# Kernel tuning notes

Hardware: AMD Instinct MI355X
Metric: run time of the kernel (lower is better)

Reference implementation:

```python
"""Hybrid bidirectional encoder block (Hymba-style parallel head groups).

Each layer: RMSNorm -> ONE combined input projection whose columns are split
between (A) differential-attention heads with symmetric ALiBi and (B) a
bidirectional RG-LRU (Griffin) recurrent branch with a centred width-4
depthwise conv and a GeLU gate -> concat of both groups -> ONE output
projection -> residual; then RMSNorm -> SwiGLU FFN -> residual. One final RMSNorm.

Inputs : x_prompt (BATCH, SEQ, D_MODEL), x_sample (DEC_BATCH, DEC_SEQ, D_MODEL),
         per-layer weights stacked on a leading DEPTH axis.
Outputs: (y_prompt (BATCH, SEQ, D_MODEL), y_sample (DEC_BATCH, DEC_SEQ, D_MODEL)).
"""
import math
import jax, jax.numpy as jnp
from jax import lax

D_MODEL = 1024
BATCH = 16
SEQ = 2048
DEPTH = 1
DEC_BATCH = 8
DEC_SEQ = 4096

MIX_WIDTH = D_MODEL
ATT_WIDTH = MIX_WIDTH // 2
LRU_WIDTH = MIX_WIDTH - ATT_WIDTH
N_ATT_HEADS = 4
HEAD_DV = ATT_WIDTH // N_ATT_HEADS
HEAD_DK = HEAD_DV // 2
QK_WIDTH = N_ATT_HEADS * 2 * HEAD_DK
N_LRU_BLOCKS = 8
LRU_BLOCK = LRU_WIDTH // N_LRU_BLOCKS
CONV_W = 4
CONV_PAD_L = 2
RG_C = 8.0
D_FF = ((8 * D_MODEL // 3 + 255) // 256) * 256
IN_WIDTH = 2 * QK_WIDTH + ATT_WIDTH + 2 * LRU_WIDTH
Q_BLOCK = 128
NORM_EPS = 1e-6


def rmsnorm(x, g):
    xf = x.astype(jnp.float32)
    y = xf * lax.rsqrt(jnp.mean(xf * xf, axis=-1, keepdims=True) + NORM_EPS)
    return (y * g.astype(jnp.float32)).astype(x.dtype)


def alibi_slopes(n):
    return jnp.asarray([2.0 ** (-8.0 * (h + 1) / n) for h in range(n)], dtype=jnp.float32)


def diff_attention(q, k, v, lam):
    """q, k: (B,S,H,2,DK); v: (B,S,H,DV); lam: scalar. Bidirectional, ALiBi."""
    B, S = q.shape[0], q.shape[1]
    nb = S // Q_BLOCK
    scale = 1.0 / math.sqrt(HEAD_DK)
    slopes = alibi_slopes(N_ATT_HEADS)
    qb = q.reshape(B, nb, Q_BLOCK, N_ATT_HEADS, 2, HEAD_DK).transpose(1, 0, 2, 3, 4, 5)
    starts = jnp.arange(nb, dtype=jnp.int32) * Q_BLOCK
    kpos = jnp.arange(S, dtype=jnp.int32)

    def block(args):
        qblk, start = args
        s = jnp.einsum('bqhmd,bkhmd->bhmqk', qblk, k,
                       preferred_element_type=jnp.float32) * scale
        qpos = start + jnp.arange(Q_BLOCK, dtype=jnp.int32)
        dist = jnp.abs(qpos[:, None] - kpos[None, :]).astype(jnp.float32)
        s = s - slopes[None, :, None, None, None] * dist[None, None, None]
        p = jax.nn.softmax(s, axis=-1)
        w = p[:, :, 0] - lam * p[:, :, 1]
        return jnp.einsum('bhqk,bkhd->bqhd', w.astype(v.dtype), v)

    o = lax.map(block, (qb, starts))
    return o.transpose(1, 0, 2, 3, 4).reshape(B, S, N_ATT_HEADS, HEAD_DV)


def centred_dwconv(x, w, b):
    """x: (B,S,C); w: (CONV_W,C); output t sees x[t-2..t+1]."""
    S = x.shape[1]
    xp = jnp.pad(x, ((0, 0), (CONV_PAD_L, CONV_W - 1 - CONV_PAD_L), (0, 0)))
    out = xp[:, 0:S] * w[0]
    for j in range(1, CONV_W):
        out = out + xp[:, j:j + S] * w[j]
    return out + b


def _lin_combine(left, right):
    a1, b1 = left
    a2, b2 = right
    return a1 * a2, a2 * b1 + b2


def rg_lru(x, w_r, b_r, w_i, b_i, lam, reverse):
    """x: (B,S,W). h_t = a_t*h_{t-1} + sqrt(1-a_t^2)*(i_t*x_t), one direction."""
    B, S, W = x.shape
    xf = x.astype(jnp.float32)
    xb = xf.reshape(B, S, N_LRU_BLOCKS, LRU_BLOCK)
    r = jax.nn.sigmoid(jnp.einsum('bsnc,ncd->bsnd', xb, w_r.astype(jnp.float32)).reshape(B, S, W)
                       + b_r.astype(jnp.float32))
    i = jax.nn.sigmoid(jnp.einsum('bsnc,ncd->bsnd', xb, w_i.astype(jnp.float32)).reshape(B, S, W)
                       + b_i.astype(jnp.float32))
    log_a = -RG_C * r * jax.nn.softplus(-lam.astype(jnp.float32))
    a = jnp.exp(log_a)
    mult = jnp.sqrt(jnp.maximum(-jnp.expm1(2.0 * log_a), 1e-12))
    bterm = mult * (i * xf)
    _, h = lax.associative_scan(_lin_combine, (a, bterm), axis=1, reverse=reverse)
    return h


def encoder_layer(x, layer, norm_mix, w_in, conv_w, conv_b, w_rg, b_rg, w_ig, b_ig,
                  lru_lambda, lambda_q1, lambda_k1, lambda_q2, lambda_k2, subln_g,
                  w_out, norm_ffn, w_gate, w_up, w_down):
    B, S, _ = x.shape
    lam_init = 0.8 - 0.6 * math.exp(-0.3 * layer)
    h = rmsnorm(x, norm_mix)
    proj = h @ w_in
    q, k, v, xr, gate = jnp.split(
        proj, [QK_WIDTH, 2 * QK_WIDTH, 2 * QK_WIDTH + ATT_WIDTH,
               2 * QK_WIDTH + ATT_WIDTH + LRU_WIDTH], axis=-1)
    q = q.reshape(B, S, N_ATT_HEADS, 2, HEAD_DK)
    k = k.reshape(B, S, N_ATT_HEADS, 2, HEAD_DK)
    v = v.reshape(B, S, N_ATT_HEADS, HEAD_DV)
    f32 = jnp.float32
    lam = (jnp.exp(jnp.sum(lambda_q1.astype(f32) * lambda_k1.astype(f32)))
           - jnp.exp(jnp.sum(lambda_q2.astype(f32) * lambda_k2.astype(f32))) + lam_init)
    o = diff_attention(q, k, v, lam)
    o = rmsnorm(o, subln_g) * (1.0 - lam_init)
    o = o.reshape(B, S, ATT_WIDTH)
    xc = centred_dwconv(xr, conv_w, conv_b)
    hl = (rg_lru(xc, w_rg[0], b_rg[0], w_ig[0], b_ig[0], lru_lambda[0], False)
          + rg_lru(xc, w_rg[1], b_rg[1], w_ig[1], b_ig[1], lru_lambda[1], True))
    y_lru = hl.astype(x.dtype) * jax.nn.gelu(gate)
    x = x + jnp.concatenate([o.astype(x.dtype), y_lru], axis=-1) @ w_out
    h2 = rmsnorm(x, norm_ffn)
    x = x + (jax.nn.silu(h2 @ w_gate) * (h2 @ w_up)) @ w_down
    return x


def run_trunk(x, norm_mix, w_in, conv_w, conv_b, w_rg, b_rg, w_ig, b_ig, lru_lambda,
              lambda_q1, lambda_k1, lambda_q2, lambda_k2, subln_g, w_out, norm_ffn,
              w_gate, w_up, w_down, norm_final):
    for l in range(DEPTH):
        x = encoder_layer(x, l, norm_mix[l], w_in[l], conv_w[l], conv_b[l], w_rg[l], b_rg[l],
                          w_ig[l], b_ig[l], lru_lambda[l], lambda_q1[l], lambda_k1[l],
                          lambda_q2[l], lambda_k2[l], subln_g[l], w_out[l], norm_ffn[l],
                          w_gate[l], w_up[l], w_down[l])
    return rmsnorm(x, norm_final)


def setup_inputs(seed: int = 0) -> dict:
    key = jax.random.key(seed)
    ks = jax.random.split(key, 24)
    f32 = jnp.float32
    nrm = lambda k, shape, s: jax.random.normal(k, shape, f32) * s
    a8 = jax.random.uniform(ks[12], (DEPTH, 2, LRU_WIDTH), f32, 0.9, 0.999)
    a = a8 ** (1.0 / RG_C)
    lru_lambda = jnp.log(a) - jnp.log1p(-a)
    return {
        "x_prompt": nrm(ks[0], (BATCH, SEQ, D_MODEL), 1.0),
        "x_sample": nrm(ks[1], (DEC_BATCH, DEC_SEQ, D_MODEL), 1.0),
        "norm_mix": 1.0 + nrm(ks[2], (DEPTH, D_MODEL), 0.02),
        "w_in": nrm(ks[3], (DEPTH, D_MODEL, IN_WIDTH), D_MODEL ** -0.5),
        "conv_w": nrm(ks[4], (DEPTH, CONV_W, LRU_WIDTH), CONV_W ** -0.5),
        "conv_b": nrm(ks[5], (DEPTH, LRU_WIDTH), 0.02),
        "w_rg": nrm(ks[6], (DEPTH, 2, N_LRU_BLOCKS, LRU_BLOCK, LRU_BLOCK), LRU_BLOCK ** -0.5),
        "b_rg": nrm(ks[7], (DEPTH, 2, LRU_WIDTH), 0.02),
        "w_ig": nrm(ks[8], (DEPTH, 2, N_LRU_BLOCKS, LRU_BLOCK, LRU_BLOCK), LRU_BLOCK ** -0.5),
        "b_ig": nrm(ks[9], (DEPTH, 2, LRU_WIDTH), 0.02),
        "lru_lambda": lru_lambda,
        "lambda_q1": nrm(ks[10], (DEPTH, HEAD_DK), 0.1),
        "lambda_k1": nrm(ks[11], (DEPTH, HEAD_DK), 0.1),
        "lambda_q2": nrm(ks[13], (DEPTH, HEAD_DK), 0.1),
        "lambda_k2": nrm(ks[14], (DEPTH, HEAD_DK), 0.1),
        "subln_g": 1.0 + nrm(ks[15], (DEPTH, HEAD_DV), 0.02),
        "w_out": nrm(ks[16], (DEPTH, MIX_WIDTH, D_MODEL), MIX_WIDTH ** -0.5),
        "norm_ffn": 1.0 + nrm(ks[17], (DEPTH, D_MODEL), 0.02),
        "w_gate": nrm(ks[18], (DEPTH, D_MODEL, D_FF), D_MODEL ** -0.5),
        "w_up": nrm(ks[19], (DEPTH, D_MODEL, D_FF), D_MODEL ** -0.5),
        "w_down": nrm(ks[20], (DEPTH, D_FF, D_MODEL), D_FF ** -0.5),
        "norm_final": 1.0 + nrm(ks[21], (D_MODEL,), 0.02),
    }


def reference(x_prompt, x_sample, norm_mix, w_in, conv_w, conv_b, w_rg, b_rg, w_ig, b_ig,
              lru_lambda, lambda_q1, lambda_k1, lambda_q2, lambda_k2, subln_g, w_out,
              norm_ffn, w_gate, w_up, w_down, norm_final):
    y_prompt = run_trunk(x_prompt, norm_mix, w_in, conv_w, conv_b, w_rg, b_rg, w_ig, b_ig,
                         lru_lambda, lambda_q1, lambda_k1, lambda_q2, lambda_k2, subln_g,
                         w_out, norm_ffn, w_gate, w_up, w_down, norm_final)
    y_sample = run_trunk(x_sample, norm_mix, w_in, conv_w, conv_b, w_rg, b_rg, w_ig, b_ig,
                         lru_lambda, lambda_q1, lambda_k1, lambda_q2, lambda_k2, subln_g,
                         w_out, norm_ffn, w_gate, w_up, w_down, norm_final)
    return (y_prompt, y_sample)
```

## Files before the change

kernel.hip:

```cpp
#include <hip/hip_runtime.h>
#include <hip/hip_cooperative_groups.h>
#include <cstdio>
#include <cstdint>
namespace cg = cooperative_groups;

#define LAS __attribute__((address_space(3)))
typedef unsigned short bf16_t;
typedef short bf16x8 __attribute__((ext_vector_type(8)));
typedef short s16x4 __attribute__((ext_vector_type(4)));
typedef float f32x2 __attribute__((ext_vector_type(2)));
typedef float f32x4 __attribute__((ext_vector_type(4)));
typedef float f32x16 __attribute__((ext_vector_type(16)));
typedef unsigned u32x2 __attribute__((ext_vector_type(2)));
typedef unsigned u32x4 __attribute__((ext_vector_type(4)));

constexpr int DM = 1024, MTOK = 65536, NPROJ = 2560, DFF = 2816, NGU = 2 * DFF;
constexpr int PROMPT_ROWS = 32768, S_P = 2048, S_S = 4096;
constexpr int COL_Q = 0, COL_G = 512, COL_K = 1024, COL_V = 1536, COL_XR = 2048;
constexpr float EPS = 1e-6f;
constexpr float LOG2E = 1.4426950408889634f;
constexpr float QSCALE = 0.125f * LOG2E;
constexpr int NWAVES = 8, NTHREADS = 512;

constexpr size_t MiB = 1u << 20;
// ... 184 lines not shown
#undef PG8_WAIT_L
#undef PG8_BAR
#undef PG8_SCHED
}
}

namespace att {
constexpr int PITCH = NPROJ, QBLK = 32, KVBLK = 64;
constexpr int SHM_V = KVBLK * 128 * 2, SHM_K = KVBLK * 64 * 2, OFF_K = 2 * SHM_V, OFF_WS = OFF_K + 2 * SHM_K;
constexpr float THR = 8.f;
#define KSWZ64(row, cb) ((row) * 128 + ((cb) ^ ((((row) >> 1) & 7) << 4)))
#define SBAR() __builtin_amdgcn_sched_barrier(0)
__device__ __forceinline__ int crow(int r, int hi) { return (r & 3) + 8 * (r >> 2) + 4 * hi; }

__device__ __forceinline__ void partialSM(f32x16& p0, f32x16& p1, float& m_reg, float& alpha, float mp, float dj0) {
#pragma unroll
    for (int r = 0; r < 16; ++r) { const float c = (float)((r & 3) + 8 * (r >> 2));
        p0[r] = __builtin_fmaf(-mp, __builtin_fabsf(dj0 + c), p0[r]); p1[r] = __builtin_fmaf(-mp, __builtin_fabsf(dj0 + (c + 32.f)), p1[r]); }
    float pmax = p0[0];
#pragma unroll
    for (int r = 1; r < 16; ++r) pmax = fmaxf(pmax, p0[r]);
#pragma unroll
    for (int r = 0; r < 16; ++r) pmax = fmaxf(pmax, p1[r]);
    { auto rr = __builtin_amdgcn_permlane32_swap(__float_as_uint(pmax), __float_as_uint(pmax), false, false);
      pmax = fmaxf(__uint_as_float(rr[0]), __uint_as_float(rr[1])); }
    float mn;
    if (__builtin_expect(__all(pmax - m_reg <= THR), 1)) { mn = m_reg; alpha = 1.f; }
    else { mn = fmaxf(m_reg, pmax); alpha = __builtin_amdgcn_exp2f(m_reg - mn); m_reg = mn; }
#pragma unroll
    for (int r = 0; r < 16; ++r) { p0[r] -= mn; p1[r] -= mn; }
#pragma unroll
    for (int r = 0; r < 16; ++r) p0[r] = __builtin_amdgcn_exp2f(p0[r]);
}
__device__ __forceinline__ void finishSM(f32x16& p0, f32x16& p1, float alpha, float& l_reg, bf16x8& pa0, bf16x8& pa1, bf16x8& pa2, bf16x8& pa3) {
#pragma unroll
    for (int r = 0; r < 16; ++r) p1[r] = __builtin_amdgcn_exp2f(p1[r]);
    float ps = 0;
#pragma unroll
    for (int r = 0; r < 16; ++r) ps += p0[r];
#pragma unroll
    for (int r = 0; r < 16; ++r) ps += p1[r];
    { auto rr = __builtin_amdgcn_permlane32_swap(__float_as_uint(ps), __float_as_uint(ps), false, false);
      ps = __uint_as_float(rr[0]) + __uint_as_float(rr[1]); }
    l_reg = l_reg * alpha + ps;
#define PK4(P, BASE, OUT) do { unsigned a0 = cvt_pk_bf16(P[BASE + 0], P[BASE + 1]), a1 = cvt_pk_bf16(P[BASE + 2], P[BASE + 3]);   \
    unsigned b0 = cvt_pk_bf16(P[BASE + 4], P[BASE + 5]), b1 = cvt_pk_bf16(P[BASE + 6], P[BASE + 7]);                              \
    auto r0 = __builtin_amdgcn_permlane32_swap(a0, b0, false, false); auto r1 = __builtin_amdgcn_permlane32_swap(a1, b1, false, false); \
    u32x4 w = {r0[0], r1[0], r0[1], r1[1]}; OUT = *reinterpret_cast<bf16x8*>(&w); } while (0)
    PK4(p0, 0, pa0); PK4(p0, 8, pa1); PK4(p1, 0, pa2); PK4(p1, 8, pa3);
#undef PK4
}
__device__ __forceinline__ void qkt(f32x16& p0, f32x16& p1, const char* Ks, const bf16x8* qr, int r32, int hi) {
    p0 = f32x16{}; p1 = f32x16{};
#pragma unroll
    for (int d0 = 0; d0 < 4; ++d0) { const int cb = d0 * 32 + hi * 16;
        const bf16x8 b0 = *reinterpret_cast<const bf16x8*>(Ks + KSWZ64(r32, cb));
        const bf16x8 b1 = *reinterpret_cast<const bf16x8*>(Ks + KSWZ64(32 + r32, cb));
        p0 = __builtin_amdgcn_mfma_f32_32x32x16_bf16(b0, qr[d0], p0, 0, 0, 0);
        p1 = __builtin_amdgcn_mfma_f32_32x32x16_bf16(b1, qr[d0], p1, 0, 0, 0); }
}
__device__ __forceinline__ int v_st(int k, int c) { const int kk = (k & ~0xC) | ((k & 4) << 1) | ((k & 8) >> 1); return ((kk >> 3) * 4 + (c >> 5)) * 512 + ((kk & 7) * 32 + (c & 31)) * 2; }
__device__ __forceinline__ int v_rd_base(int lane) { return ((lane & 3) << 3) | (((lane >> 2) & 3) << 6) | (((lane >> 4) & 1) << 5) | (((lane >> 5) & 1) << 8); }
constexpr int v_rd_off(int d0, int ks, int half) { return d0 * 512 + ks * 4096 + half * 2048; }
template <int OFF> __device__ __forceinline__ s16x4 tr_read(int vb) {
    s16x4 r; asm volatile("ds_read_b64_tr_b16 %0, %1 offset:%2" : "=&v"(r) : "v"(vb), "i"(OFF) : "memory"); return r;
}
template <int D0> __device__ __forceinline__ void pv_one(f32x16& od, int vb, bf16x8 pa0, bf16x8 pa1, bf16x8 pa2, bf16x8 pa3) {
    const s16x4 l0 = tr_read<v_rd_off(D0, 0, 0)>(vb), h0 = tr_read<v_rd_off(D0, 0, 1)>(vb), l1 = tr_read<v_rd_off(D0, 1, 0)>(vb), h1 = tr_read<v_rd_off(D0, 1, 1)>(vb);
    const s16x4 l2 = tr_read<v_rd_off(D0, 2, 0)>(vb), h2 = tr_read<v_rd_off(D0, 2, 1)>(vb), l3 = tr_read<v_rd_off(D0, 3, 0)>(vb), h3 = tr_read<v_rd_off(D0, 3, 1)>(vb);
    asm volatile("s_waitcnt lgkmcnt(0)" ::: "memory"); SBAR();
#define PK(L, H) (bf16x8){L[0], L[1], L[2], L[3], H[0], H[1], H[2], H[3]}
    od = __builtin_amdgcn_mfma_f32_32x32x16_bf16(pa0, PK(l0, h0), od, 0, 0, 0);
    od = __builtin_amdgcn_mfma_f32_32x32x16_bf16(pa1, PK(l1, h1), od, 0, 0, 0);
    od = __builtin_amdgcn_mfma_f32_32x32x16_bf16(pa2, PK(l2, h2), od, 0, 0, 0);
    od = __builtin_amdgcn_mfma_f32_32x32x16_bf16(pa3, PK(l3, h3), od, 0, 0, 0);
#undef PK
}
__device__ __forceinline__ void pv_d0(f32x16* o, int vb, bf16x8 pa0, bf16x8 pa1, bf16x8 pa2, bf16x8 pa3) {
    pv_one<0>(o[0], vb, pa0, pa1, pa2, pa3); pv_one<1>(o[1], vb, pa0, pa1, pa2, pa3); pv_one<2>(o[2], vb, pa0, pa1, pa2, pa3); pv_one<3>(o[3], vb, pa0, pa1, pa2, pa3);
}

template <int PASS>
__device__ __forceinline__ void attn_pass(const bf16_t* __restrict__ Qb, const bf16_t* __restrict__ Kh, const bf16_t* __restrict__ Vh, int NT, int t0, int ipos0, float mp,
                                          float lam, const float* __restrict__ subg, float* stash, bf16_t* Ob, char* lds) {
    int tid = threadIdx.x; asm volatile("" : "+v"(tid));
    const int wid = tid >> 6, lane = tid & 63, r32 = lane & 31, hi = lane >> 5;
    char* V_lds = lds; char* K_lds = lds + OFF_K;
    float* ws = (float*)(lds + OFF_WS) + wid * 64; float* li_l = ws; float* al_l = ws + 32;
    float m_reg = -1e30f, l_reg = 0; f32x16 o[4] = {}; bf16x8 qr[4];
    const bf16_t* Qw = Qb + (long)(wid * QBLK + r32) * PITCH + hi * 8;
#pragma unroll
    for (int d0 = 0; d0 < 4; ++d0) qr[d0] = *reinterpret_cast<const bf16x8*>(Qw + d0 * 16);
    const int sr = tid >> 4, sc = (tid & 15) * 8, vst0 = v_st(sr, sc), vst1 = v_st(32 + sr, sc);
    const int kr = tid >> 3, kc = (tid & 7) * 8, kst = KSWZ64(kr, kc * 2);
    const int vb0 = (int)(uintptr_t)V_lds + v_rd_base(lane);
    const int ipos = ipos0 + wid * QBLK + r32;
    struct { bf16x8 vs0, vs1, ks0; } sr_[2];
#define TJ(j) ((t0 + (j)) & (NT - 1))
#define DJ0(j) ((float)(TJ(j) * KVBLK + 4 * hi - ipos))
#define SLOAD(i, j) do { const long k0_ = (long)TJ(j) * KVBLK; sr_[i].vs0 = *reinterpret_cast<const bf16x8*>(&Vh[(k0_ + sr) * PITCH + sc]); \
    sr_[i].vs1 = *reinterpret_cast<const bf16x8*>(&Vh[(k0_ + 32 + sr) * PITCH + sc]); sr_[i].ks0 = *reinterpret_cast<const bf16x8*>(&Kh[(k0_ + kr) * PITCH + kc]); } while (0)
#define SWRITE(b, i) do { *(bf16x8*)(V_lds + (b) * SHM_V + vst0) = sr_[i].vs0; *(bf16x8*)(V_lds + (b) * SHM_V + vst1) = sr_[i].vs1; \
    *(bf16x8*)(K_lds + (b) * SHM_K + kst) = sr_[i].ks0; } while (0)
#define SWAIT() asm volatile("s_waitcnt vmcnt(3)" ::: "memory")
#define RESC(a) do { if (__any((a) < 1.f)) { if (hi == 0) al_l[r32] = (a); asm volatile("s_waitcnt lgkmcnt(0)" ::: "memory"); \
    _Pragma("unroll") for (int d = 0; d < 4; ++d) _Pragma("unroll") for (int r = 0; r < 16; ++r) o[d][r] *= al_l[crow(r, hi)]; } } while (0)
    f32x16 pA0, pA1, pB0, pB1; float alA, alB; bf16x8 pa0, pa1, pa2, pa3;
    constexpr int SE = 0, SO = 1;
    SLOAD(SE, 0); asm volatile("s_waitcnt vmcnt(0)" ::: "memory"); SWRITE(0, SE); __syncthreads();
    qkt(pA0, pA1, K_lds, qr, r32, hi); partialSM(pA0, pA1, m_reg, alA, mp, DJ0(0));
    SLOAD(SO, 1); if (2 < NT) SLOAD(SE, 2);
    SWAIT(); SWRITE(1, SO); __syncthreads();
    for (int j = 1; j + 1 < NT; j += 2) {
        SBAR(); qkt(pB0, pB1, K_lds + SHM_K, qr, r32, hi);
        finishSM(pA0, pA1, alA, l_reg, pa0, pa1, pa2, pa3); SBAR();
        SLOAD(SO, j + 2); SBAR();
        pv_d0(o, vb0, pa0, pa1, pa2, pa3); partialSM(pB0, pB1, m_reg, alB, mp, DJ0(j));
        __syncthreads(); SWAIT(); SWRITE(0, SE);
        RESC(alB); __syncthreads();
        SBAR(); qkt(pA0, pA1, K_lds, qr, r32, hi);
        finishSM(pB0, pB1, alB, l_reg, pa0, pa1, pa2, pa3); SBAR();
        if (j + 3 < NT) SLOAD(SE, j + 3); SBAR();
        pv_d0(o, vb0 + SHM_V, pa0, pa1, pa2, pa3); partialSM(pA0, pA1, m_reg, alA, mp, DJ0(j + 1));
        __syncthreads(); SWAIT(); SWRITE(1, SO);
        RESC(alA); __syncthreads();
    }
    SBAR(); qkt(pB0, pB1, K_lds + SHM_K, qr, r32, hi);
    finishSM(pA0, pA1, alA, l_reg, pa0, pa1, pa2, pa3); SBAR();
    pv_d0(o, vb0, pa0, pa1, pa2, pa3); partialSM(pB0, pB1, m_reg, alB, mp, DJ0(NT - 1));
    __syncthreads(); RESC(alB);
    finishSM(pB0, pB1, alB, l_reg, pa0, pa1, pa2, pa3); SBAR();
    pv_d0(o, vb0 + SHM_V, pa0, pa1, pa2, pa3);
    if (hi == 0) li_l[r32] = l_reg; asm volatile("s_waitcnt lgkmcnt(0)" ::: "memory");
    float rli[16];
#pragma unroll
    for (int r = 0; r < 16; ++r) rli[r] = __builtin_amdgcn_rcpf(li_l[crow(r, hi)]);
    float* st = stash + (long)(wid * QBLK) * 128 + r32;
    if (PASS == 0) {
#pragma unroll
        for (int r = 0; r < 16; ++r) { const int orow = crow(r, hi);
#pragma unroll
            for (int d0 = 0; d0 < 4; ++d0) st[orow * 128 + d0 * 32] = o[d0][r] * rli[r]; }
    } else {
        float g8[4];
#pragma unroll
        for (int d0 = 0; d0 < 4; ++d0) g8[d0] = 0.8f * subg[d0 * 32 + r32];
        bf16_t* Ow = Ob + (long)(wid * QBLK) * PITCH + r32;
#pragma unroll
        for (int r = 0; r < 16; ++r) { const int orow = crow(r, hi); float ss = 0.f;
#pragma unroll
            for (int d0 = 0; d0 < 4; ++d0) { const float dl = st[orow * 128 + d0 * 32] - lam * (o[d0][r] * rli[r]); o[d0][r] = dl; ss += dl * dl; }
            ss += __shfl_xor(ss, 1); ss += __shfl_xor(ss, 2); ss += __shfl_xor(ss, 4); ss += __shfl_xor(ss, 8); ss += __shfl_xor(ss, 16);
            const float rn = __builtin_amdgcn_rsqf(ss * (1.0f / 128.0f) + EPS);
#pragma unroll
            for (int d0 = 0; d0 < 4; ++d0) Ow[(long)orow * PITCH + d0 * 32] = (bf16_t)(cvt_pk_bf16(o[d0][r] * rn * g8[d0], 0.f) & 0xffffu); }
    }
    asm volatile("s_waitcnt vmcnt(0) lgkmcnt(0)" ::: "memory");
    __syncthreads();
#undef TJ
#undef DJ0
#undef SLOAD
#undef SWRITE
#undef SWAIT
#undef RESC
}
}

namespace lru {
constexpr int T = 128, PITCH = NPROJ;
constexpr int OFF_XC = 0, OFF_G = 16384, OFF_CAR = OFF_G + T * 128 * 4, OFF_CIN = OFF_CAR + 16 * 64 * 8;
__device__ __forceinline__ int crow(int r, int hi) { return (r & 3) + 8 * (r >> 2) + 4 * hi; }
__device__ __forceinline__ float gelu_tanh(float x) { const float u = 0.7978845608028654f * (x + 0.044715f * x * x * x); return x * fast_sigmoid(2.0f * u); }

template <int DIR>
__device__ __forceinline__ void lru_dir(bf16_t* proj, bf16_t* hf, long R0, int S, int n, const float* __restrict__ conv_w, const float* __restrict__ conv_b,
                                        const float* __restrict__ w_rg, const float* __restrict__ b_rg, const float* __restrict__ w_ig, const float* __restrict__ b_ig,
                                        const float* __restrict__ lam, char* lds) {
    int tid = threadIdx.x; asm volatile("" : "+v"(tid));
    const int wid = tid >> 6, lane = tid & 63, r32 = lane & 31, hi = lane >> 5;
    const int cp = tid & 31, tsub = tid >> 5, c0 = 2 * cp;
    float* G = (float*)(lds + OFF_G); f32x2* CAR = (f32x2*)(lds + OFF_CAR); float* CIN = (float*)(lds + OFF_CIN);
    float cw[4][2], cb[2], k1[2];
#pragma unroll
    for (int e = 0; e < 2; ++e) { const int ch = n * 64 + c0 + e;
#pragma unroll
        for (int j = 0; j < 4; ++j) cw[j][e] = conv_w[j * 512 + ch];
        cb[e] = conv_b[ch];
        const float sp = log1pf(expf(-lam[DIR * 512 + ch]));
        k1[e] = -8.0f * sp * LOG2E; }
    const int ct = wid & 3, gtype = ct >> 1, dcol = (ct & 1) * 32 + r32;
    const float* Wg = (gtype ? w_ig : w_rg) + (size_t)(DIR * 8 + n) * 64 * 64;
    const float gbias = (gtype ? b_ig : b_rg)[DIR * 512 + n * 64 + dcol];
    bf16x8 bfr[4];
#pragma unroll
    for (int ks = 0; ks < 4; ++ks) { float wv[8];
#pragma unroll
        for (int j = 0; j < 8; ++j) wv[j] = Wg[(ks * 16 + 8 * hi + j) * 64 + dcol];
        u32x4 w; w.x = cvt_pk_bf16(wv[0], wv[1]); w.y = cvt_pk_bf16(wv[2], wv[3]); w.z = cvt_pk_bf16(wv[4], wv[5]); w.w = cvt_pk_bf16(wv[6], wv[7]);
        bfr[ks] = *reinterpret_cast<bf16x8*>(&w); }
    if (tid < 128) CIN[tid] = 0.f;
    __syncthreads();
    const int NC = S / T;
    for (int ci = 0; ci < NC; ++ci) {
        const int ck = DIR ? (NC - 1 - ci) : ci, t0 = ck * T, par = ci & 1;
        float xin[11][2];
#pragma unroll
        for (int k = 0; k < 11; ++k) { const int tb = t0 + 8 * tsub - 2 + k; unsigned v = 0u;
            if (tb >= 0 && tb < S) v = *(const unsigned*)(proj + (R0 + tb) * PITCH + COL_XR + n * 64 + c0);
            xin[k][0] = bf16lo(v); xin[k][1] = bf16hi(v); }
        float xc[8][2];
#pragma unroll
        for (int k = 0; k < 8; ++k)
#pragma unroll
            for (int e = 0; e < 2; ++e) xc[k][e] = cb[e] + cw[0][e] * xin[k][e] + cw[1][e] * xin[k + 1][e] + cw[2][e] * xin[k + 2][e] + cw[3][e] * xin[k + 3][e];
#pragma unroll
        for (int k = 0; k < 8; ++k) { const int tl = 8 * tsub + k;
            *(unsigned*)(lds + OFF_XC + tl * 128 + ((((c0 >> 3) ^ ((tl >> 1) & 7))) << 4) + (c0 & 7) * 2) = cvt_pk_bf16(xc[k][0], xc[k][1]); }
        __syncthreads();
#pragma unroll
        for (int rt2 = 0; rt2 < 2; ++rt2) { const int rt = (wid >> 2) * 2 + rt2; f32x16 acc = {};
#pragma unroll
            for (int ks = 0; ks < 4; ++ks) { const int row = rt * 32 + r32, cbb = ks * 32 + hi * 16;
                const bf16x8 a = *reinterpret_cast<const bf16x8*>(lds + OFF_XC + row * 128 + (cbb ^ (((row >> 1) & 7) << 4)));
                acc = __builtin_amdgcn_mfma_f32_32x32x16_bf16(a, bfr[ks], acc, 0, 0, 0); }
#pragma unroll
            for (int r = 0; r < 16; ++r) G[(rt * 32 + crow(r, hi)) * 128 + ct * 32 + r32] = fast_sigmoid(acc[r] + gbias); }
        __syncthreads();
        float av[8][2], bv[8][2];
#pragma unroll
        for (int k = 0; k < 8; ++k) { const int tl = 8 * tsub + k; const f32x2 rg = *(const f32x2*)&G[tl * 128 + c0], ig = *(const f32x2*)&G[tl * 128 + 64 + c0];
#pragma unroll
            for (int e = 0; e < 2; ++e) { const float l2a = rg[e] * k1[e]; av[k][e] = __builtin_amdgcn_exp2f(l2a);
                const float x = l2a * (2.0f * 0.6931471805599453f);
                float q = 1.0f + x * (1.0f / 6.0f); q = 1.0f + x * 0.2f * q; q = 1.0f + x * 0.25f * q; q = 1.0f + x * (1.0f / 3.0f) * q; q = 1.0f + x * 0.5f * q;
                const float m2 = fmaxf(-x * q, 1e-12f);
                bv[k][e] = __builtin_amdgcn_sqrtf(m2) * ig[e] * xc[k][e]; } }
        float A[2] = {1.f, 1.f}, Hh[2] = {0.f, 0.f};
#pragma unroll
        for (int kk = 0; kk < 8; ++kk) { const int k = DIR ? 7 - kk : kk;
#pragma unroll
            for (int e = 0; e < 2; ++e) { Hh[e] = av[k][e] * Hh[e] + bv[k][e]; A[e] *= av[k][e]; } }
        CAR[tsub * 64 + c0] = (f32x2){A[0], Hh[0]}; CAR[tsub * 64 + c0 + 1] = (f32x2){A[1], Hh[1]};
        __syncthreads();
        float h[2] = {CIN[par * 64 + c0], CIN[par * 64 + c0 + 1]};
        if (DIR == 0) { for (int s = 0; s < tsub; ++s) { const f32x2 q0 = CAR[s * 64 + c0], q1 = CAR[s * 64 + c0 + 1]; h[0] = q0[0] * h[0] + q0[1]; h[1] = q1[0] * h[1] + q1[1]; } }
        else { for (int s = 15; s > tsub; --s) { const f32x2 q0 = CAR[s * 64 + c0], q1 = CAR[s * 64 + c0 + 1]; h[0] = q0[0] * h[0] + q0[1]; h[1] = q1[0] * h[1] + q1[1]; } }
#pragma unroll
        for (int kk = 0; kk < 8; ++kk) { const int k = DIR ? 7 - kk : kk; const long row = R0 + t0 + 8 * tsub + k;
            h[0] = av[k][0] * h[0] + bv[k][0]; h[1] = av[k][1] * h[1] + bv[k][1];
            if (DIR == 0) { *(unsigned*)(hf + row * 512 + n * 64 + c0) = cvt_pk_bf16(h[0], h[1]); }
            else { const unsigned hv = *(const unsigned*)(hf + row * 512 + n * 64 + c0); unsigned* gp = (unsigned*)(proj + row * PITCH + COL_G + n * 64 + c0); const unsigned gv = *gp;
                const float y0 = (bf16lo(hv) + h[0]) * gelu_tanh(bf16lo(gv)), y1 = (bf16hi(hv) + h[1]) * gelu_tanh(bf16hi(gv));
                *gp = cvt_pk_bf16(y0, y1); } }
        if (tsub == (DIR ? 0 : 15)) { CIN[(par ^ 1) * 64 + c0] = h[0]; CIN[(par ^ 1) * 64 + c0 + 1] = h[1]; }
    }
    asm volatile("s_waitcnt vmcnt(0) lgkmcnt(0)" ::: "memory");
    __syncthreads();
}
}

#ifndef PH_MASK
#define PH_MASK 0x7f
#endif
struct Args { const float* in[22]; float* out; unsigned char* ws; };

__device__ __forceinline__ void transpose_item(const float* __restrict__ W, int K, int N, int k0, int n0, bf16_t* WT, int drow0, const float* __restrict__ ksc, float csc, LAS float* scr, int lane) {
#pragma unroll 8
    for (int i = 0; i < 32; ++i) { const int kk = 2 * i + (lane >> 5); const float s = (ksc ? ksc[k0 + kk] : 1.0f) * csc; scr[kk * 33 + (lane & 31)] = W[(size_t)(k0 + kk) * N + n0 + (lane & 31)] * s; }
    asm volatile("s_waitcnt lgkmcnt(0)" ::: "memory");
    const int c = lane & 7;
#pragma unroll
    for (int j = 0; j < 4; ++j) { const int n = (lane >> 3) + 8 * j; const LAS float* s = scr + (8 * c) * 33 + n;
        u32x4 o; o.x = cvt_pk_bf16(s[0 * 33], s[1 * 33]); o.y = cvt_pk_bf16(s[2 * 33], s[3 * 33]); o.z = cvt_pk_bf16(s[4 * 33], s[5 * 33]); o.w = cvt_pk_bf16(s[6 * 33], s[7 * 33]);
        *(u32x4*)(WT + (size_t)(drow0 + n) * K + k0 + 8 * c) = o; }
    asm volatile("s_waitcnt lgkmcnt(0)" ::: "memory");
}

__global__ void __launch_bounds__(NTHREADS, 2) mega_fwd(Args args) {
    extern __shared__ __attribute__((aligned(16))) unsigned char lds[];
    cg::grid_group grid = cg::this_grid();
    const int tid = threadIdx.x, lane = tid & 63, wave = __builtin_amdgcn_readfirstlane(tid >> 6);
    const int G = gridDim.x, bx = blockIdx.x;
    const int vcu = (G % 8 == 0) ? (bx % 8) * (G / 8) + bx / 8 : bx;
    unsigned char* ws = args.ws;
    const float* x_p = args.in[0]; const float* x_s = args.in[1];
    bf16_t* Win_t = (bf16_t*)(ws + WS_WIN); bf16_t* Wout_t = (bf16_t*)(ws + WS_WOUT); bf16_t* Wgu_t = (bf16_t*)(ws + WS_WGU); bf16_t* Wdn_t = (bf16_t*)(ws + WS_WDN);
    float* SSQ = (float*)(ws + WS_SSQ); bf16_t* XN = (bf16_t*)(ws + WS_XN); bf16_t* HF = (bf16_t*)(ws + WS_HF); float* STASH = (float*)(ws + WS_STASH);
    bf16_t* PROJ = (bf16_t*)(ws + WS_PROJ); bf16_t* HB = (bf16_t*)(ws + WS_H);
    float* out = args.out;
    const int gw = vcu * NWAVES + wave, NGW = G * NWAVES;

    if (PH_MASK & 1) {
        LAS float* scr = (LAS float*)((LAS unsigned char*)lds + wave * 16384);
        constexpr int I_IN = 16 * 80, I_OUT = 16 * 32, I_G = 16 * 88, I_U = 16 * 88, I_D = 44 * 32;
        constexpr int NITEMS = I_IN + I_OUT + I_G + I_U + I_D;
        for (int it = gw; it < NITEMS; it += NGW) {
            int r = it;
            if (r < I_IN) { const int kb = r / 80, nb = r % 80, n0 = nb * 32, reg = n0 >> 9, off = n0 & 511;
                const int dbase = reg == 0 ? COL_Q : reg == 1 ? COL_K : reg == 2 ? COL_V : reg == 3 ? COL_XR : COL_G;
                transpose_item(args.in[3], DM, NPROJ, kb * 64, n0, Win_t, dbase + off, nullptr, reg == 0 ? QSCALE : 1.0f, scr, lane); continue; } r -= I_IN;
            if (r < I_OUT) { const int kb = r / 32, nb = r % 32; transpose_item(args.in[16], DM, DM, kb * 64, nb * 32, Wout_t, nb * 32, nullptr, 1.0f, scr, lane); continue; } r -= I_OUT;
            if (r < I_G) { const int kb = r / 88, nb = r % 88, n0 = nb * 32; transpose_item(args.in[18], DM, DFF, kb * 64, n0, Wgu_t, 256 * (n0 >> 7) + (n0 & 127), args.in[17], 1.0f, scr, lane); continue; } r -= I_G;
            if (r < I_U) { const int kb = r / 88, nb = r % 88, n0 = nb * 32; transpose_item(args.in[19], DM, DFF, kb * 64, n0, Wgu_t, 256 * (n0 >> 7) + 128 + (n0 & 127), args.in[17], 1.0f, scr, lane); continue; } r -= I_U;
            { const int kb = r / 32, nb = r % 32; transpose_item(args.in[20], DFF, DM, kb * 64, nb * 32, Wdn_t, nb * 32, nullptr, 1.0f, scr, lane); }
        }
        const f32x4* g4 = (const f32x4*)args.in[2];
        for (int m = gw; m < MTOK; m += NGW) {
            const float* xrow = (m < PROMPT_ROWS) ? x_p + (size_t)m * DM : x_s + (size_t)(m - PROMPT_ROWS) * DM;
            const f32x4* xr = (const f32x4*)xrow + lane; f32x4 v[4]; float s = 0.f;
#pragma unroll
            for (int j = 0; j < 4; ++j) { v[j] = xr[64 * j]; s += (v[j].x * v[j].x + v[j].y * v[j].y) + (v[j].z * v[j].z + v[j].w * v[j].w); }
            const float rstd = __builtin_amdgcn_rsqf(wave_sum(s) * (1.0f / DM) + EPS);
            u32x2* o8 = (u32x2*)(XN + (size_t)m * DM) + lane;
#pragma unroll
            for (int j = 0; j < 4; ++j) { const f32x4 gg = g4[lane + 64 * j]; u32x2 w; w.x = cvt_pk_bf16(v[j].x * rstd * gg.x, v[j].y * rstd * gg.y); w.y = cvt_pk_bf16(v[j].z * rstd * gg.z, v[j].w * rstd * gg.w); o8[64 * j] = w; }
        }
    }
    grid.sync();

    if (PH_MASK & 2) { pg8::Gemm g{XN, Win_t, DM, MTOK, NPROJ, DM}; pg8::StaticOrder S; S.init(MTOK, NPROJ, G, bx);
      pg8::EpiStoreBf16 E{PROJ, NPROJ};
      pg8::gemm_phase(( LAS unsigned char*)lds, g, S, E); }
    grid.sync();

    if (PH_MASK & 4) {
        float lam;
        { float s1 = 0.f, s2 = 0.f;
          for (int i = 0; i < 64; ++i) { s1 += args.in[11][i] * args.in[12][i]; s2 += args.in[13][i] * args.in[14][i]; }
          lam = expf(s1) - expf(s2) + 0.2f; }
        float* stash = STASH + (size_t)bx * 256 * 128;
        constexpr int U_AS = 512, U_AP = 512, U_LS = 64, U_LP = 128, U_TOT = U_AS + U_AP + U_LS + U_LP;
        for (int u = vcu; u < U_TOT; u += G) {
            if (u < U_AS + U_AP) {
#ifndef NO_ATT
                int s, h, qb, S;
                if (u < U_AS) { const int pair = u >> 4; s = 16 + (pair >> 2); h = pair & 3; qb = u & 15; S = S_S; }
                else { const int u2 = u - U_AS, pair = u2 >> 3; s = pair >> 2; h = pair & 3; qb = u2 & 7; S = S_P; }
                const long R0 = (s < 16) ? (long)s * S_P : (long)PROMPT_ROWS + (long)(s - 16) * S_S;
                const float mp = exp2f(-2.0f * (float)(h + 1)) * LOG2E;
                bf16_t* base = PROJ + R0 * NPROJ;
                bf16_t* Qb = base + (long)(qb * 256) * NPROJ + COL_Q + h * 128;
                const bf16_t* Kh = base + COL_K + h * 128; const bf16_t* Vh = base + COL_V + h * 128;
                const int NT = S / 64, t0 = qb * 4;
                att::attn_pass<0>(Qb, Kh, Vh, NT, t0, qb * 256, mp, lam, args.in[15], stash, Qb, (char*)lds);
                att::attn_pass<1>(Qb + 64, Kh + 64, Vh, NT, t0, qb * 256, mp, lam, args.in[15], stash, Qb, (char*)lds);
#endif
            } else {
#ifndef NO_LRU
                int s, n, S;
                if (u < U_AS + U_AP + U_LS) { const int u2 = u - (U_AS + U_AP); s = 16 + (u2 >> 3); n = u2 & 7; S = S_S; }
                else { const int u2 = u - (U_AS + U_AP + U_LS); s = u2 >> 3; n = u2 & 7; S = S_P; }
                const long R0 = (s < 16) ? (long)s * S_P : (long)PROMPT_ROWS + (long)(s - 16) * S_S;
                lru::lru_dir<0>(PROJ, HF, R0, S, n, args.in[4], args.in[5], args.in[6], args.in[7], args.in[8], args.in[9], args.in[10], (char*)lds);
                lru::lru_dir<1>(PROJ, HF, R0, S, n, args.in[4], args.in[5], args.in[6], args.in[7], args.in[8], args.in[9], args.in[10], (char*)lds);
#endif
            }
        }
    }
    grid.sync();

    if (PH_MASK & 8) { pg8::Gemm g{PROJ, Wout_t, NPROJ, MTOK, DM, DM}; pg8::StaticOrder S; S.init(MTOK, DM, G, bx);
      pg8::EpiResid<true> E{x_p, x_s, out, XN, SSQ};
      pg8::gemm_phase((LAS unsigned char*)lds, g, S, E); }
    grid.sync();

    if (PH_MASK & 16) { pg8::Gemm g{XN, Wgu_t, DM, MTOK, NGU, DM}; pg8::StaticOrder S; S.init(MTOK, NGU, G, bx);
      pg8::EpiSwiGLU E{SSQ, HB};
      pg8::gemm_phase((LAS unsigned char*)lds, g, S, E); }
    grid.sync();

    if (PH_MASK & 32) { pg8::Gemm g{HB, Wdn_t, DFF, MTOK, DM, DFF}; pg8::StaticOrder S; S.init(MTOK, DM, G, bx);
      pg8::EpiResid<false> E{out, out + (size_t)PROMPT_ROWS * DM, out, nullptr, SSQ};
      pg8::gemm_phase((LAS unsigned char*)lds, g, S, E); }
    grid.sync();

    if (PH_MASK & 64) {
        const f32x4* g4 = (const f32x4*)args.in[21];
        for (int m = gw; m < MTOK; m += NGW) {
            float sv = (lane < 16) ? SSQ[(size_t)m * 16 + lane] : 0.f;
            sv += __shfl_xor(sv, 1); sv += __shfl_xor(sv, 2); sv += __shfl_xor(sv, 4); sv += __shfl_xor(sv, 8);
            const float tot = __shfl(sv, 0);
            const float rstd = __builtin_amdgcn_rsqf(tot * (1.0f / DM) + EPS);
            f32x4* xr = (f32x4*)(out + (size_t)m * DM) + lane;
#pragma unroll
            for (int j = 0; j < 4; ++j) { const f32x4 gg = g4[lane + 64 * j]; f32x4 v = xr[64 * j]; v.x *= rstd * gg.x; v.y *= rstd * gg.y; v.z *= rstd * gg.z; v.w *= rstd * gg.w; xr[64 * j] = v; }
        }
    }
}

extern "C" void kernel_launch(void* const* d_in, const int* in_sizes, int n_in, void* d_out, int out_size, void* d_ws, size_t ws_size, hipStream_t stream) {
    static int grid_blocks = 0;
    if (grid_blocks == 0) {
        if (n_in != 22 || in_sizes[0] != PROMPT_ROWS * DM || in_sizes[1] != PROMPT_ROWS * DM || out_size != MTOK * DM || ws_size < WS_END) {
            fprintf(stderr, "kernel_launch: shape mismatch (n_in %d, in0 %d, out %d, ws %zu)\n", n_in, n_in > 0 ? in_sizes[0] : -1, out_size, ws_size); grid_blocks = -1; return; }
        int dev = 0, cus = 0, per_cu = 0;
        hipGetDevice(&dev);
        hipDeviceGetAttribute(&cus, hipDeviceAttributeMultiprocessorCount, dev);
        if (hipFuncSetAttribute((const void*)mega_fwd, hipFuncAttributeMaxDynamicSharedMemorySize, LDS_BYTES) != hipSuccess) { fprintf(stderr, "kernel_launch: hipFuncSetAttribute failed\n"); grid_blocks = -1; return; }
        if (hipOccupancyMaxActiveBlocksPerMultiprocessor(&per_cu, (const void*)mega_fwd, NTHREADS, LDS_BYTES) != hipSuccess || per_cu < 1) { fprintf(stderr, "kernel_launch: occupancy query failed (%d)\n", per_cu); grid_blocks = -1; return; }
        grid_blocks = cus * 1;
    }
    if (grid_blocks < 0) return;
    Args a{};
    for (int i = 0; i < 22; ++i) a.in[i] = (const float*)d_in[i];
    a.out = (float*)d_out; a.ws = (unsigned char*)d_ws;
    void* kargs[] = {&a};
    hipError_t e = hipLaunchCooperativeKernel((const void*)mega_fwd, dim3(grid_blocks), dim3(NTHREADS), kargs, LDS_BYTES, stream);
    if (e != hipSuccess) fprintf(stderr, "kernel_launch: cooperative launch failed: %s (grid %d)\n", hipGetErrorString(e), grid_blocks);
}
```

Baseline: 3.108 ms.

## Replace grid syncs with XCD-hierarchical barrier, add work-stealing queues and LRU prefetch

Swaps cooperative grid.sync for a two-level barrier that counts blocks per XCD and then across XCDs, aiming to cut cross-die synchronisation cost. The static round-robin assignment of attention and LRU units is replaced by eight atomic work queues, with blocks starting on the queue for their XCD and stealing from others, to balance the uneven unit costs. The LRU scan now prefetches the next chunk's conv inputs and backward-pass hf/gate values into registers to hide global load latency. It adds a memset of control words on each launch, spin-with-timeout barrier logic and optional probe paths (disabled by default) that rerun phases for timing.

```diff
diff --git a/kernel.hip b/kernel.hip
--- a/kernel.hip
+++ b/kernel.hip
@@ -290,7 +290,7 @@
 
 template <int PASS>
 __device__ __forceinline__ void attn_pass(const bf16_t* __restrict__ Qb, const bf16_t* __restrict__ Kh, const bf16_t* __restrict__ Vh, int NT, int t0, int ipos0, float mp,
-                                          float lam, const float* __restrict__ subg, float* stash, bf16_t* Ob, char* lds) {
+                                          float lam, const float* __restrict__ subg, float* stash, bf16_t* Ob, int opitch, char* lds) {
     int tid = threadIdx.x; asm volatile("" : "+v"(tid));
     const int wid = tid >> 6, lane = tid & 63, r32 = lane & 31, hi = lane >> 5;
     char* V_lds = lds; char* K_lds = lds + OFF_K;
@@ -353,7 +353,7 @@
         float g8[4];
 #pragma unroll
         for (int d0 = 0; d0 < 4; ++d0) g8[d0] = 0.8f * subg[d0 * 32 + r32];
-        bf16_t* Ow = Ob + (long)(wid * QBLK) * PITCH + r32;
+        bf16_t* Ow = Ob + (long)(wid * QBLK) * opitch + r32;
 #pragma unroll
         for (int r = 0; r < 16; ++r) { const int orow = crow(r, hi); float ss = 0.f;
 #pragma unroll
@@ -361,7 +361,7 @@
             ss += __shfl_xor(ss, 1); ss += __shfl_xor(ss, 2); ss += __shfl_xor(ss, 4); ss += __shfl_xor(ss, 8); ss += __shfl_xor(ss, 16);
             const float rn = __builtin_amdgcn_rsqf(ss * (1.0f / 128.0f) + EPS);
 #pragma unroll
-            for (int d0 = 0; d0 < 4; ++d0) Ow[(long)orow * PITCH + d0 * 32] = (bf16_t)(cvt_pk_bf16(o[d0][r] * rn * g8[d0], 0.f) & 0xffffu); }
+            for (int d0 = 0; d0 < 4; ++d0) Ow[(long)orow * opitch + d0 * 32] = (bf16_t)(cvt_pk_bf16(o[d0][r] * rn * g8[d0], 0.f) & 0xffffu); }
     }
     asm volatile("s_waitcnt vmcnt(0) lgkmcnt(0)" ::: "memory");
     __syncthreads();
@@ -380,7 +380,7 @@
 __device__ __forceinline__ int crow(int r, int hi) { return (r & 3) + 8 * (r >> 2) + 4 * hi; }
 __device__ __forceinline__ float gelu_tanh(float x) { const float u = 0.7978845608028654f * (x + 0.044715f * x * x * x); return x * fast_sigmoid(2.0f * u); }
 
-template <int DIR>
+template <int DIR, bool DRY = false>
 __device__ __forceinline__ void lru_dir(bf16_t* proj, bf16_t* hf, long R0, int S, int n, const float* __restrict__ conv_w, const float* __restrict__ conv_b,
                                         const float* __restrict__ w_rg, const float* __restrict__ b_rg, const float* __restrict__ w_ig, const float* __restrict__ b_ig,
                                         const float* __restrict__ lam, char* lds) {
@@ -409,13 +409,21 @@
     if (tid < 128) CIN[tid] = 0.f;
     __syncthreads();
     const int NC = S / T;
+    unsigned xn_[11], hfn_[8], gtn_[8];
+#define LRU_PREFETCH(ci_) do { const int ck_ = DIR ? (NC - 1 - (ci_)) : (ci_); const int tq_ = ck_ * T + 8 * tsub; \
+        _Pragma("unroll") for (int k = 0; k < 11; ++k) { const int tb = tq_ - 2 + k; xn_[k] = 0u; \
+            if (tb >= 0 && tb < S) xn_[k] = *(const unsigned*)(proj + (R0 + tb) * PITCH + COL_XR + n * 64 + c0); } \
+        if (DIR) { _Pragma("unroll") for (int k = 0; k < 8; ++k) { const long row_ = R0 + tq_ + k; \
+            hfn_[k] = *(const unsigned*)(hf + row_ * 512 + n * 64 + c0); gtn_[k] = *(const unsigned*)(proj + row_ * PITCH + COL_G + n * 64 + c0); } } } while (0)
+    LRU_PREFETCH(0);
     for (int ci = 0; ci < NC; ++ci) {
         const int ck = DIR ? (NC - 1 - ci) : ci, t0 = ck * T, par = ci & 1;
-        float xin[11][2];
-#pragma unroll
-        for (int k = 0; k < 11; ++k) { const int tb = t0 + 8 * tsub - 2 + k; unsigned v = 0u;
-            if (tb >= 0 && tb < S) v = *(const unsigned*)(proj + (R0 + tb) * PITCH + COL_XR + n * 64 + c0);
-            xin[k][0] = bf16lo(v); xin[k][1] = bf16hi(v); }
+        float xin[11][2]; unsigned hfv[8], gtv[8];
+#pragma unroll
+        for (int k = 0; k < 11; ++k) { xin[k][0] = bf16lo(xn_[k]); xin[k][1] = bf16hi(xn_[k]); }
+#pragma unroll
+        for (int k = 0; k < 8; ++k) { hfv[k] = hfn_[k]; gtv[k] = gtn_[k]; }
+        if (ci + 1 < NC) LRU_PREFETCH(ci + 1);
         float xc[8][2];
 #pragma unroll
         for (int k = 0; k < 8; ++k)
@@ -457,18 +465,87 @@
         for (int kk = 0; kk < 8; ++kk) { const int k = DIR ? 7 - kk : kk; const long row = R0 + t0 + 8 * tsub + k;
             h[0] = av[k][0] * h[0] + bv[k][0]; h[1] = av[k][1] * h[1] + bv[k][1];
             if (DIR == 0) { *(unsigned*)(hf + row * 512 + n * 64 + c0) = cvt_pk_bf16(h[0], h[1]); }
-            else { const unsigned hv = *(const unsigned*)(hf + row * 512 + n * 64 + c0); unsigned* gp = (unsigned*)(proj + row * PITCH + COL_G + n * 64 + c0); const unsigned gv = *gp;
+            else { const unsigned hv = hfv[k]; unsigned* gp = (unsigned*)(proj + row * PITCH + COL_G + n * 64 + c0); const unsigned gv = gtv[k]; if (DRY) gp = (unsigned*)(hf + row * 512 + n * 64 + c0);
                 const float y0 = (bf16lo(hv) + h[0]) * gelu_tanh(bf16lo(gv)), y1 = (bf16hi(hv) + h[1]) * gelu_tanh(bf16hi(gv));
                 *gp = cvt_pk_bf16(y0, y1); } }
         if (tsub == (DIR ? 0 : 15)) { CIN[(par ^ 1) * 64 + c0] = h[0]; CIN[(par ^ 1) * 64 + c0 + 1] = h[1]; }
     }
+#undef LRU_PREFETCH
     asm volatile("s_waitcnt vmcnt(0) lgkmcnt(0)" ::: "memory");
     __syncthreads();
 }
 }
 
+typedef __attribute__((address_space(1))) unsigned gu32;
+#define RLX_AGENT __ATOMIC_RELAXED, __HIP_MEMORY_SCOPE_AGENT
+constexpr int LDSCTL_OFF = 131072, MISC_OFF = LDSCTL_OFF + 320;
+constexpr int CW_BAR = 4096, CW_QUEUE = 8192;
+#define XB_TMO      128
+#define XB_XCNT(j)  (256  + 64 * (j))
+#define XB_XSUB(j)  (1280 + 64 * (j))
+#define XB_XGEN(j)  (2304 + 64 * (j))
+#define XB_TOP      3328
+#define XB_TOPGEN   3392
+#define XCD_BAR_WORDS 3456
+#define XB_SPIN_CAP (1u << 22)
+__device__ __forceinline__ unsigned xb_ld(unsigned* p)              { return __hip_atomic_load(p, __ATOMIC_RELAXED, __HIP_MEMORY_SCOPE_AGENT); }
+__device__ __forceinline__ unsigned xb_add(unsigned* p, unsigned v) { return __hip_atomic_fetch_add(p, v, __ATOMIC_RELAXED, __HIP_MEMORY_SCOPE_AGENT); }
+__device__ __forceinline__ unsigned xb_xcc_id() { return (unsigned)__builtin_amdgcn_s_getreg((3 << 11) | 20) & 0xFu; }
+#define XB_SPIN(cond, bar) do { unsigned _sp = 0; while (cond) { __builtin_amdgcn_s_sleep(1); \
+    if ((++_sp & 255u) == 0u) { if (xb_ld(&(bar)[XB_TMO])) break; if (_sp > XB_SPIN_CAP) { atomicAdd(&(bar)[XB_TMO], 1u); break; } } } } while (0)
+struct XcdBarrier { unsigned* bar; unsigned x; volatile LAS unsigned* st; };
+__device__ __forceinline__ XcdBarrier xcd_barrier_post(unsigned* bar, volatile LAS unsigned* st) {
+    XcdBarrier b; b.bar = bar; b.x = xb_xcc_id(); b.st = st;
+    if (threadIdx.x == 0) (void)xb_add(&bar[XB_XCNT(b.x)], 1u);
+    return b;
+}
+__device__ __forceinline__ void xcd_barrier_complete(unsigned* bar, unsigned x, unsigned& nloc, unsigned& nx) {
+    const unsigned G = gridDim.x * gridDim.y * gridDim.z;
+    unsigned sum, cnt, mine, sp = 0u;
+    for (;;) {
+        sum = 0u; cnt = 0u; mine = 0u;
+#pragma unroll
+        for (unsigned j = 0; j < 16; ++j) { const unsigned c = xb_ld(&bar[XB_XCNT(j)]); sum += c; cnt += (c > 0u) ? 1u : 0u; mine = (j == x) ? c : mine; }
+        if (sum == G) break;
+        __builtin_amdgcn_s_sleep(1);
+        if ((++sp & 255u) == 0u) { if (xb_ld(&bar[XB_TMO])) break; if (sp > XB_SPIN_CAP) { atomicAdd(&bar[XB_TMO], 1u); break; } }
+    }
+    nloc = mine > 0u ? mine : 1u; nx = cnt > 0u ? cnt : 1u;
+}
+__device__ __forceinline__ void xcd_barrier(const XcdBarrier& b) {
+    asm volatile("s_waitcnt vmcnt(0)" ::: "memory");
+    __syncthreads();
+    if (threadIdx.x == 0) {
+        unsigned* bar = b.bar;
+        __builtin_amdgcn_s_waitcnt(0);
+        unsigned nloc = b.st[0], nx = b.st[1];
+        if (nloc == 0u) { xcd_barrier_complete(bar, b.x, nloc, nx); b.st[0] = nloc; b.st[1] = nx; }
+        const unsigned old = xb_add(&bar[XB_XSUB(b.x)], 1u);
+        const unsigned gen = old / nloc;
+        if (old + 1u == (gen + 1u) * nloc) {
+            __builtin_amdgcn_fence(__ATOMIC_RELEASE, "agent");
+            asm volatile("s_waitcnt vmcnt(0)" ::: "memory");
+            const unsigned og = xb_add(&bar[XB_TOP], 1u);
+            const unsigned tg = og / nx;
+            if (og + 1u == (tg + 1u) * nx) xb_add(&bar[XB_TOPGEN], 1u);
+            else XB_SPIN(xb_ld(&bar[XB_TOPGEN]) == tg, bar);
+            __builtin_amdgcn_fence(__ATOMIC_ACQUIRE, "agent");
+            xb_add(&bar[XB_XGEN(b.x)], 1u);
+            asm volatile("s_waitcnt vmcnt(0)" ::: "memory");
+        } else {
+            XB_SPIN(xb_ld(&bar[XB_XGEN(b.x)]) == gen, bar);
+            __builtin_amdgcn_fence(__ATOMIC_ACQUIRE, "agent");
+            asm volatile("s_waitcnt vmcnt(0)" ::: "memory");
+        }
+    }
+    __syncthreads();
+}
+
 #ifndef PH_MASK
 #define PH_MASK 0x7f
+#endif
+#ifndef PROBE
+#define PROBE 0
 #endif
 struct Args { const float* in[22]; float* out; unsigned char* ws; };
 
@@ -497,6 +574,11 @@
     bf16_t* PROJ = (bf16_t*)(ws + WS_PROJ); bf16_t* HB = (bf16_t*)(ws + WS_H);
     float* out = args.out;
     const int gw = vcu * NWAVES + wave, NGW = G * NWAVES;
+    unsigned* ctl = (unsigned*)(ws + WS_CTL);
+    for (int u = tid; u < (LDS_BYTES - LDSCTL_OFF) / 4; u += NTHREADS) ((LAS unsigned*)((LAS unsigned char*)lds + LDSCTL_OFF))[u] = 0u;
+    __syncthreads();
+    volatile LAS unsigned* MISC = (volatile LAS unsigned*)((LAS unsigned char*)lds + MISC_OFF);
+    const XcdBarrier xbar = xcd_barrier_post(ctl + CW_BAR, MISC + 8);
 
     if (PH_MASK & 1) {
         LAS float* scr = (LAS float*)((LAS unsigned char*)lds + wave * 16384);
@@ -528,8 +610,9 @@
 
     if (PH_MASK & 2) { pg8::Gemm g{XN, Win_t, DM, MTOK, NPROJ, DM}; pg8::StaticOrder S; S.init(MTOK, NPROJ, G, bx);
       pg8::EpiStoreBf16 E{PROJ, NPROJ};
-      pg8::gemm_phase(( LAS unsigned char*)lds, g, S, E); }
-    grid.sync();
+      pg8::gemm_phase(( LAS unsigned char*)lds, g, S, E);
+      if (PROBE == 1) { __syncthreads(); pg8::gemm_phase(( LAS unsigned char*)lds, g, S, E); } }
+    xcd_barrier(xbar);
 
     if (PH_MASK & 4) {
         float lam;
@@ -537,50 +620,66 @@
           for (int i = 0; i < 64; ++i) { s1 += args.in[11][i] * args.in[12][i]; s2 += args.in[13][i] * args.in[14][i]; }
           lam = expf(s1) - expf(s2) + 0.2f; }
         float* stash = STASH + (size_t)bx * 256 * 128;
-        constexpr int U_AS = 512, U_AP = 512, U_LS = 64, U_LP = 128, U_TOT = U_AS + U_AP + U_LS + U_LP;
-        for (int u = vcu; u < U_TOT; u += G) {
-            if (u < U_AS + U_AP) {
+        constexpr int L_AS = 64, L_LS = 8, L_AP = 64, L_LP = 16, L_TOT = L_AS + L_LS + L_AP + L_LP;
+        unsigned qcur = xbar.x & 7u, qtried = 0u;
+        for (;;) {
+            if (tid == 0) { unsigned idx = 0u;
+                while (qtried < 8u) { idx = xb_add(ctl + CW_QUEUE + 64 * qcur, 1u); if (idx < (unsigned)L_TOT) break; qcur = (qcur + 1u) & 7u; ++qtried; }
+                MISC[16] = (qtried < 8u) ? (qcur * 256u + idx) : 0xffffffffu; }
+            __syncthreads();
+            const unsigned uv = MISC[16];
+            __syncthreads();
+            if (uv == 0xffffffffu) break;
+            const int lx = (int)(uv >> 8), li = (int)(uv & 255u);
+            if (li < L_AS || (li >= L_AS + L_LS && li < L_AS + L_LS + L_AP)) {
 #ifndef NO_ATT
                 int s, h, qb, S;
-                if (u < U_AS) { const int pair = u >> 4; s = 16 + (pair >> 2); h = pair & 3; qb = u & 15; S = S_S; }
-                else { const int u2 = u - U_AS, pair = u2 >> 3; s = pair >> 2; h = pair & 3; qb = u2 & 7; S = S_P; }
+                if (li < L_AS) { const int pair = 4 * lx + (li >> 4); s = 16 + (pair >> 2); h = pair & 3; qb = li & 15; S = S_S; }
+                else { const int l2 = li - (L_AS + L_LS), pair = 8 * lx + (l2 >> 3); s = pair >> 2; h = pair & 3; qb = l2 & 7; S = S_P; }
                 const long R0 = (s < 16) ? (long)s * S_P : (long)PROMPT_ROWS + (long)(s - 16) * S_S;
                 const float mp = exp2f(-2.0f * (float)(h + 1)) * LOG2E;
                 bf16_t* base = PROJ + R0 * NPROJ;
                 bf16_t* Qb = base + (long)(qb * 256) * NPROJ + COL_Q + h * 128;
                 const bf16_t* Kh = base + COL_K + h * 128; const bf16_t* Vh = base + COL_V + h * 128;
                 const int NT = S / 64, t0 = qb * 4;
-                att::attn_pass<0>(Qb, Kh, Vh, NT, t0, qb * 256, mp, lam, args.in[15], stash, Qb, (char*)lds);
-                att::attn_pass<1>(Qb + 64, Kh + 64, Vh, NT, t0, qb * 256, mp, lam, args.in[15], stash, Qb, (char*)lds);
+                if (PROBE == 2) { bf16_t* dry = (bf16_t*)(ws + 128 * MiB) + (size_t)bx * 256 * 128;
+                    att::attn_pass<0>(Qb, Kh, Vh, NT, t0, qb * 256, mp, lam, args.in[15], stash, dry, 128, (char*)lds);
+                    att::attn_pass<1>(Qb + 64, Kh + 64, Vh, NT, t0, qb * 256, mp, lam, args.in[15], stash, dry, 128, (char*)lds); }
+                att::attn_pass<0>(Qb, Kh, Vh, NT, t0, qb * 256, mp, lam, args.in[15], stash, Qb, NPROJ, (char*)lds);
+                att::attn_pass<1>(Qb + 64, Kh + 64, Vh, NT, t0, qb * 256, mp, lam, args.in[15], stash, Qb, NPROJ, (char*)lds);
 #endif
             } else {
 #ifndef NO_LRU
                 int s, n, S;
-                if (u < U_AS + U_AP + U_LS) { const int u2 = u - (U_AS + U_AP); s = 16 + (u2 >> 3); n = u2 & 7; S = S_S; }
-                else { const int u2 = u - (U_AS + U_AP + U_LS); s = u2 >> 3; n = u2 & 7; S = S_P; }
+                if (li < L_AS + L_LS) { s = 16 + lx; n = li - L_AS; S = S_S; }
+                else { const int l2 = li - (L_AS + L_LS + L_AP); s = 2 * lx + (l2 >> 3); n = l2 & 7; S = S_P; }
                 const long R0 = (s < 16) ? (long)s * S_P : (long)PROMPT_ROWS + (long)(s - 16) * S_S;
+                if (PROBE == 3) {
+                    lru::lru_dir<0, true>(PROJ, HF, R0, S, n, args.in[4], args.in[5], args.in[6], args.in[7], args.in[8], args.in[9], args.in[10], (char*)lds);
+                    lru::lru_dir<1, true>(PROJ, HF, R0, S, n, args.in[4], args.in[5], args.in[6], args.in[7], args.in[8], args.in[9], args.in[10], (char*)lds); }
                 lru::lru_dir<0>(PROJ, HF, R0, S, n, args.in[4], args.in[5], args.in[6], args.in[7], args.in[8], args.in[9], args.in[10], (char*)lds);
                 lru::lru_dir<1>(PROJ, HF, R0, S, n, args.in[4], args.in[5], args.in[6], args.in[7], args.in[8], args.in[9], args.in[10], (char*)lds);
 #endif
             }
         }
     }
-    grid.sync();
+    xcd_barrier(xbar);
 
     if (PH_MASK & 8) { pg8::Gemm g{PROJ, Wout_t, NPROJ, MTOK, DM, DM}; pg8::StaticOrder S; S.init(MTOK, DM, G, bx);
       pg8::EpiResid<true> E{x_p, x_s, out, XN, SSQ};
       pg8::gemm_phase((LAS unsigned char*)lds, g, S, E); }
-    grid.sync();
+    xcd_barrier(xbar);
 
     if (PH_MASK & 16) { pg8::Gemm g{XN, Wgu_t, DM, MTOK, NGU, DM}; pg8::StaticOrder S; S.init(MTOK, NGU, G, bx);
       pg8::EpiSwiGLU E{SSQ, HB};
-      pg8::gemm_phase((LAS unsigned char*)lds, g, S, E); }
-    grid.sync();
+      pg8::gemm_phase((LAS unsigned char*)lds, g, S, E);
+      if (PROBE == 1) { __syncthreads(); pg8::gemm_phase((LAS unsigned char*)lds, g, S, E); } }
+    xcd_barrier(xbar);
 
     if (PH_MASK & 32) { pg8::Gemm g{HB, Wdn_t, DFF, MTOK, DM, DFF}; pg8::StaticOrder S; S.init(MTOK, DM, G, bx);
       pg8::EpiResid<false> E{out, out + (size_t)PROMPT_ROWS * DM, out, nullptr, SSQ};
       pg8::gemm_phase((LAS unsigned char*)lds, g, S, E); }
-    grid.sync();
+    xcd_barrier(xbar);
 
     if (PH_MASK & 64) {
         const f32x4* g4 = (const f32x4*)args.in[21];
@@ -602,13 +701,14 @@
         if (n_in != 22 || in_sizes[0] != PROMPT_ROWS * DM || in_sizes[1] != PROMPT_ROWS * DM || out_size != MTOK * DM || ws_size < WS_END) {
             fprintf(stderr, "kernel_launch: shape mismatch (n_in %d, in0 %d, out %d, ws %zu)\n", n_in, n_in > 0 ? in_sizes[0] : -1, out_size, ws_size); grid_blocks = -1; return; }
         int dev = 0, cus = 0, per_cu = 0;
-        hipGetDevice(&dev);
-        hipDeviceGetAttribute(&cus, hipDeviceAttributeMultiprocessorCount, dev);
+        (void)hipGetDevice(&dev);
+        (void)hipDeviceGetAttribute(&cus, hipDeviceAttributeMultiprocessorCount, dev);
         if (hipFuncSetAttribute((const void*)mega_fwd, hipFuncAttributeMaxDynamicSharedMemorySize, LDS_BYTES) != hipSuccess) { fprintf(stderr, "kernel_launch: hipFuncSetAttribute failed\n"); grid_blocks = -1; return; }
         if (hipOccupancyMaxActiveBlocksPerMultiprocessor(&per_cu, (const void*)mega_fwd, NTHREADS, LDS_BYTES) != hipSuccess || per_cu < 1) { fprintf(stderr, "kernel_launch: occupancy query failed (%d)\n", per_cu); grid_blocks = -1; return; }
         grid_blocks = cus * 1;
     }
     if (grid_blocks < 0) return;
+    if (hipMemsetAsync((char*)d_ws + WS_CTL, 0, CTL_BYTES, stream) != hipSuccess) { fprintf(stderr, "kernel_launch: hipMemsetAsync failed\n"); return; }
     Args a{};
     for (int i = 0; i < 22; ++i) a.in[i] = (const float*)d_in[i];
     a.out = (float*)d_out; a.ws = (unsigned char*)d_ws;
```

Result: faster. 2.860 ms (-8.0%).
